# Kernel optimization log

Hardware: AMD Instinct MI355X
Metric: run time of the kernel (lower is better)

Reference implementation:

```python
"""One inference step of a hybrid flow-matching backbone (Hymba-style parallel head groups:
bidirectional RWKV-7 time mixing + chunked gMLP spatial gating, SwiGLU channel mixer, adaLN
modulation, context as an un-noised prefix sharing the trunk weights).

Inputs:
  x_prompt    (BATCH, SEQ, D_MODEL)          context tokens of new requests (group i)
  x_sample    (DEC_BATCH, DEC_SEQ, D_MODEL)  noisy latent tokens on a GRID_W-wide grid (group ii)
  state_rwkv  (DEC_BATCH, DEPTH, 2, N_HEADS_A, HEAD_A, HEAD_A) cached final context-scan states
              of group (ii) (axis 2: 0 = forward scan, 1 = backward scan; matrix S[v, k])
  c           (DEC_BATCH, D_MODEL)           conditioning vector of the latent requests
  c_ctx       (D_MODEL,)                     learned conditioning vector for context tokens
  + per-layer weights stacked on a leading DEPTH axis.
Outputs (tuple):
  y_prompt        (BATCH, SEQ, D_MODEL)          context stream after the last layer + final RMSNorm
  y_sample        (DEC_BATCH, DEC_SEQ, D_MODEL)  latent stream after the last layer + final RMSNorm
  new_state_rwkv  (BATCH, DEPTH, 2, N_HEADS_A, HEAD_A, HEAD_A) final context-scan states per layer
"""
import jax, jax.numpy as jnp
from jax import lax

D_MODEL = 2048
BATCH = 16
SEQ = 256
DEPTH = 4
DEC_BATCH = 4
DEC_SEQ = 4096

GRID_W = 64
D_MIX = D_MODEL
D_A = D_MIX // 2
HEAD_A = 64
N_HEADS_A = D_A // HEAD_A
D_B = D_MIX - D_A
N_GROUPS_B = 8
HEAD_B = D_B // N_GROUPS_B
CHUNK = 128
DECAY_LORA = 64
A_LORA = 64
GATE_LORA = 160
C_SHIFT = 3 * D_A + DECAY_LORA + A_LORA + GATE_LORA
P_IN = C_SHIFT + 2 * D_B
D_FF = -(-8 * D_MODEL // (3 * 256)) * 256
RMS_EPS = 1e-6
GN_EPS = HEAD_A * 1e-5
LN_EPS = 1e-5
F32 = jnp.float32


def _rmsnorm(x, g):
    xf = x.astype(F32)
    y = xf * lax.rsqrt(jnp.mean(xf * xf, axis=-1, keepdims=True) + RMS_EPS)
    return (y * g).astype(x.dtype)


def _shift_context(p, mu):
    prev = jnp.pad(p[:, :-1], ((0, 0), (1, 0), (0, 0)))
    nxt = jnp.pad(p[:, 1:], ((0, 0), (0, 1), (0, 0)))
    return p + mu[0] * (prev - p) + mu[1] * (nxt - p)


def _shift_grid(p, mu):
    B, T, C = p.shape
    rows = T // GRID_W
    g = p.reshape(B, rows, GRID_W, C)
    left = jnp.pad(g[:, :, :-1], ((0, 0), (0, 0), (1, 0), (0, 0)))
    right = jnp.pad(g[:, :, 1:], ((0, 0), (0, 0), (0, 1), (0, 0)))
    up = jnp.pad(g[:, :-1], ((0, 0), (1, 0), (0, 0), (0, 0)))
    down = jnp.pad(g[:, 1:], ((0, 0), (0, 1), (0, 0), (0, 0)))
    out = g + mu[0] * (left - g) + mu[1] * (right - g) + mu[2] * (up - g) + mu[3] * (down - g)
    return out.reshape(B, T, C)


def _delta_scan(r, w, k, v, aa, bb, s0, reverse):
    xs = tuple(jnp.moveaxis(t, 1, 0) for t in (r, w, k, v, aa, bb))

    def step(S, inp):
        r_t, w_t, k_t, v_t, a_t, b_t = inp
        sa = jnp.einsum('bhvk,bhk->bhv', S, a_t)
        S = S * w_t[:, :, None, :] + sa[..., None] * b_t[:, :, None, :] + v_t[..., None] * k_t[:, :, None, :]
        return S, jnp.einsum('bhvk,bhk->bhv', S, r_t)

    s_fin, ys = lax.scan(step, s0, xs, reverse=reverse)
    return jnp.moveaxis(ys, 0, 1), s_fin


def _group_norm(y, w, b):
    mean = jnp.mean(y, axis=-1, keepdims=True)
    yc = y - mean
    var = jnp.mean(yc * yc, axis=-1, keepdims=True)
    return yc * lax.rsqrt(var + GN_EPS) * w + b


def _rwkv7_bidir(p, s0, lp):
    dtype = p.dtype
    p = p.astype(F32)
    B, T, _ = p.shape
    r, k, v, wd, ad, gd = jnp.split(
        p, [D_A, 2 * D_A, 3 * D_A, 3 * D_A + DECAY_LORA, 3 * D_A + DECAY_LORA + A_LORA], axis=-1)
    heads = lambda t: t.reshape(B, T, N_HEADS_A, HEAD_A)
    kk = heads(k * lp['k_k'])
    kk = kk * lax.rsqrt(jnp.maximum(jnp.sum(kk * kk, axis=-1, keepdims=True), 1e-24))
    gate = jax.nn.sigmoid(gd) @ lp['g2']
    rh, vh = heads(r), heads(v)
    wt = jnp.tanh(wd)
    out = jnp.zeros((B, T, N_HEADS_A, HEAD_A), F32)
    finals = []
    for d in range(2):
        w_log = -jax.nn.softplus(-(lp['w0'][d] + wt @ lp['w2'][d])) - 0.5
        decay = heads(jnp.exp(-jnp.exp(w_log)))
        a = jax.nn.sigmoid(lp['a0'][d] + ad @ lp['a2'][d])
        kd = heads(k * (1.0 + (a - 1.0) * lp['k_a']))
        y, s_fin = _delta_scan(rh, decay, kd, vh, -kk, kk * heads(a),
                               s0[:, d].astype(F32), reverse=(d == 1))
        out = out + _group_norm(y, lp['gn_w'], lp['gn_b']) \
            + jnp.sum(rh * kd * lp['r_k'], axis=-1, keepdims=True) * vh
        finals.append(s_fin)
    o = (out.reshape(B, T, D_A) * gate).astype(dtype)
    return o, jnp.stack(finals, axis=1)


def _chunk_gmlp(p, lp):
    dtype = p.dtype
    B, T, _ = p.shape
    u, v = jnp.split(p, 2, axis=-1)
    v = v.astype(F32).reshape(B, T // CHUNK, CHUNK, N_GROUPS_B, HEAD_B)
    mean = jnp.mean(v, axis=-1, keepdims=True)
    vc = v - mean
    v = vc * lax.rsqrt(jnp.mean(vc * vc, axis=-1, keepdims=True) + LN_EPS) * lp['gmlp_ln_g'] + lp['gmlp_ln_b']
    s = jnp.einsum('gij,bnjgd->bnigd', lp['w_spatial'], v) + lp['b_spatial'].T[:, :, None]
    return (u * s.reshape(B, T, D_B)).astype(dtype)


def _layer(x, mod, s0, shift_fn, lp):
    sh1, sc1, g1, sh2, sc2, g2 = jnp.split(mod, 6, axis=-1)
    h = _rmsnorm(x, lp['norm1_g']) * (1.0 + sc1) + sh1
    p = h @ lp['w_in']
    o_a, s_fin = _rwkv7_bidir(shift_fn(p[..., :C_SHIFT], lp['mu_shift']), s0, lp)
    o_b = _chunk_gmlp(jax.nn.gelu(p[..., C_SHIFT:]), lp)
    x = x + g1 * (jnp.concatenate([o_a, o_b], axis=-1) @ lp['w_out'])
    h = _rmsnorm(x, lp['norm2_g']) * (1.0 + sc2) + sh2
    ff = (jax.nn.silu(h @ lp['w_ffn_gate']) * (h @ lp['w_ffn_up'])) @ lp['w_ffn_down']
    return x + g2 * ff, s_fin


def setup_inputs(seed: int = 0) -> dict:
    key = jax.random.key(seed)
    ks = jax.random.split(key, 32)
    nrm = lambda k, shape, s: jax.random.normal(k, shape, F32) * s
    L = DEPTH
    return {
        'x_prompt': nrm(ks[0], (BATCH, SEQ, D_MODEL), 1.0),
        'x_sample': nrm(ks[1], (DEC_BATCH, DEC_SEQ, D_MODEL), 1.0),
        'state_rwkv': nrm(ks[2], (DEC_BATCH, DEPTH, 2, N_HEADS_A, HEAD_A, HEAD_A), 1.0),
        'c': nrm(ks[3], (DEC_BATCH, D_MODEL), 1.0),
        'c_ctx': nrm(ks[4], (D_MODEL,), 1.0),
        'w_mod': nrm(ks[5], (L, D_MODEL, 6 * D_MODEL), 0.5 * D_MODEL ** -0.5),
        'b_mod': nrm(ks[6], (L, 6 * D_MODEL), 0.02),
        'norm1_g': 1.0 + nrm(ks[7], (L, D_MODEL), 0.05),
        'w_in': nrm(ks[8], (L, D_MODEL, P_IN), D_MODEL ** -0.5),
        'mu_shift': jax.random.uniform(ks[9], (L, 4, C_SHIFT), F32, 0.0, 0.5),
        'w0': jax.random.uniform(ks[10], (L, 2, D_A), F32, -4.0, 1.0),
        'w2': nrm(ks[11], (L, 2, DECAY_LORA, D_A), 0.5 * DECAY_LORA ** -0.5),
        'a0': nrm(ks[12], (L, 2, D_A), 0.5),
        'a2': nrm(ks[13], (L, 2, A_LORA, D_A), 0.5 * A_LORA ** -0.5),
        'g2': nrm(ks[14], (L, GATE_LORA, D_A), GATE_LORA ** -0.5),
        'k_k': 0.85 + nrm(ks[15], (L, D_A), 0.05),
        'k_a': 1.0 + nrm(ks[16], (L, D_A), 0.05),
        'r_k': nrm(ks[17], (L, N_HEADS_A, HEAD_A), 0.1),
        'gn_w': 1.0 + nrm(ks[18], (L, N_HEADS_A, HEAD_A), 0.05),
        'gn_b': nrm(ks[19], (L, N_HEADS_A, HEAD_A), 0.02),
        'gmlp_ln_g': 1.0 + nrm(ks[20], (L, N_GROUPS_B, HEAD_B), 0.05),
        'gmlp_ln_b': nrm(ks[21], (L, N_GROUPS_B, HEAD_B), 0.02),
        'w_spatial': nrm(ks[22], (L, N_GROUPS_B, CHUNK, CHUNK), CHUNK ** -0.5),
        'b_spatial': 1.0 + nrm(ks[23], (L, N_GROUPS_B, CHUNK), 0.05),
        'w_out': nrm(ks[24], (L, D_MIX, D_MODEL), D_MIX ** -0.5),
        'norm2_g': 1.0 + nrm(ks[25], (L, D_MODEL), 0.05),
        'w_ffn_gate': nrm(ks[26], (L, D_MODEL, D_FF), D_MODEL ** -0.5),
        'w_ffn_up': nrm(ks[27], (L, D_MODEL, D_FF), D_MODEL ** -0.5),
        'w_ffn_down': nrm(ks[28], (L, D_FF, D_MODEL), D_FF ** -0.5),
        'final_norm_g': 1.0 + nrm(ks[29], (D_MODEL,), 0.05),
    }


def reference(x_prompt, x_sample, state_rwkv, c, c_ctx, w_mod, b_mod, norm1_g, w_in, mu_shift,
              w0, w2, a0, a2, g2, k_k, k_a, r_k, gn_w, gn_b, gmlp_ln_g, gmlp_ln_b, w_spatial,
              b_spatial, w_out, norm2_g, w_ffn_gate, w_ffn_up, w_ffn_down, final_norm_g):
    x_ctx = x_prompt
    x_lat = x_sample
    s0_ctx = jnp.zeros((x_prompt.shape[0], 2, N_HEADS_A, HEAD_A, HEAD_A), F32)
    ctx_states = []
    for l in range(DEPTH):
        lp = {
            'norm1_g': norm1_g[l], 'w_in': w_in[l], 'mu_shift': mu_shift[l],
            'w0': w0[l], 'w2': w2[l], 'a0': a0[l], 'a2': a2[l], 'g2': g2[l],
            'k_k': k_k[l], 'k_a': k_a[l], 'r_k': r_k[l], 'gn_w': gn_w[l], 'gn_b': gn_b[l],
            'gmlp_ln_g': gmlp_ln_g[l], 'gmlp_ln_b': gmlp_ln_b[l],
            'w_spatial': w_spatial[l], 'b_spatial': b_spatial[l], 'w_out': w_out[l],
            'norm2_g': norm2_g[l], 'w_ffn_gate': w_ffn_gate[l], 'w_ffn_up': w_ffn_up[l],
            'w_ffn_down': w_ffn_down[l],
        }
        mod_ctx = (jax.nn.silu(c_ctx) @ w_mod[l] + b_mod[l])[None, None, :]
        mod_lat = (jax.nn.silu(c) @ w_mod[l] + b_mod[l])[:, None, :]
        x_ctx, s_ctx = _layer(x_ctx, mod_ctx, s0_ctx, _shift_context, lp)
        ctx_states.append(s_ctx)
        x_lat, _ = _layer(x_lat, mod_lat, state_rwkv[:, l], _shift_grid, lp)
    new_state_rwkv = jnp.stack(ctx_states, axis=1).astype(x_prompt.dtype)
    y_prompt = _rmsnorm(x_ctx, final_norm_g)
    y_sample = _rmsnorm(x_lat, final_norm_g)
    return (y_prompt, y_sample, new_state_rwkv)
```

## Files before the change

### kernel.hip

```cpp
#include <hip/hip_runtime.h>
#include <cstdio>
#include <cstdint>

#ifndef PROBE_DUP
#define PROBE_DUP -1
#endif
#ifndef PROBE_SUB
#define PROBE_SUB 0
#endif
#ifndef MK_N_LAUNCHES
#define MK_N_LAUNCHES 1
#endif

namespace pg8 {
#define PG8_LAS __attribute__((address_space(3)))
typedef unsigned short bf16_t;
typedef short bf16x8 __attribute__((ext_vector_type(8)));
typedef float f32x4 __attribute__((ext_vector_type(4)));
typedef unsigned u32x4 __attribute__((ext_vector_type(4)));
constexpr int BM = 256, BK = 64, HALF = 128, HTB = HALF * BK * 2  , STAGE_BYTES = 8 * HTB, NXCD = 8, WGM = 8;

__host__ __device__ __forceinline__ int lds_byte(int r, int c) { const int st = (r >> 4) * 2 + (c >> 5), rr = r & 15, cc = c & 31, ob = rr * 64 + cc * 2; return st * 1024 + (ob ^ (((ob >> 9) & 1) << 5)); }
__host__ __device__ __forceinline__ void stage_rc(int b, int& R, int& C) { const int st = b / 1024, sb = b % 1024, swz = sb ^ (((sb >> 9) & 1) << 5); R = (st >> 1) * 16 + swz / 64; C = (st & 1) * 32 + (swz % 64) / 2; }
__host__ __device__ __forceinline__ int perm32(int rho) { const int n = rho >> 4, i = rho & 15; return 8 * (i >> 2) + 4 * n + (i & 3); }
// ... 397 lines not shown
    constexpr int PL = I_IN + I_OUT + 2 * I_GU + I_DN;
    for (int it = gw; it < NL * PL; it += NGW) {
        const int l = it / PL; int r = it % PL;
        if (r < I_IN) { tr_item<0>(F.in[I_WIN] + (size_t)l * D * PIN, D, PIN, (bf16*)(F.ws + WS_WIN + l * SZ_WIN), scr, r, lane); continue; } r -= I_IN;
        if (r < I_OUT) { tr_item<0>(F.in[I_WOUT] + (size_t)l * D * D, D, D, (bf16*)(F.ws + WS_WOUT + l * SZ_WOUT), scr, r, lane); continue; } r -= I_OUT;
        if (r < I_GU) { tr_item<1>(F.in[I_WG] + (size_t)l * D * DFF, D, DFF, (bf16*)(F.ws + WS_WGU + l * SZ_WGU), scr, r, lane); continue; } r -= I_GU;
        if (r < I_GU) { tr_item<2>(F.in[I_WU] + (size_t)l * D * DFF, D, DFF, (bf16*)(F.ws + WS_WGU + l * SZ_WGU), scr, r, lane); continue; } r -= I_GU;
        tr_item<0>(F.in[I_WD] + (size_t)l * DFF * D, DFF, D, (bf16*)(F.ws + WS_WD + l * SZ_WD), scr, r, lane);
    }
    const int gt = bx * 512 + tid, NGT = G * 512;
    { constexpr int PADV = (PINP - PIN) * D * 2 / 16;
      for (int i = gt; i < NL * PADV; i += NGT) { const int l = i / PADV, r = i % PADV; ((u32x4*)(F.ws + WS_WIN + l * SZ_WIN + (size_t)PIN * D * 2))[r] = (u32x4){0u, 0u, 0u, 0u}; } }
    { bf16* w2t = (bf16*)(F.ws + WS_W2T); bf16* a2t = (bf16*)(F.ws + WS_A2T); bf16* g2t = (bf16*)(F.ws + WS_G2T); bf16* wsp = (bf16*)(F.ws + WS_WSP);
      for (int i = gt; i < NL * 2 * 1024 * 64; i += NGT) { const int k = i & 63, n = (i >> 6) & 1023, ld = i >> 16;
          w2t[i] = (bf16)f2bf(F.in[I_W2][((size_t)ld * 64 + k) * 1024 + n]); a2t[i] = (bf16)f2bf(F.in[I_A2][((size_t)ld * 64 + k) * 1024 + n]); }
      for (int i = gt; i < NL * 1024 * 160; i += NGT) { const int k = i % 160, n = (i / 160) & 1023, l = i / (160 * 1024);
          g2t[i] = (bf16)f2bf(F.in[I_G2][((size_t)l * 160 + k) * 1024 + n]); }
      for (int i = gt; i < NL * 8 * 128 * 128; i += NGT) wsp[i] = (bf16)f2bf(F.in[I_WSP][i]); }
    __syncthreads();
    { LAS float* sv = (LAS float*)F.lds;
      LAS float* red = (LAS float*)(F.lds + 40960);
      for (int i = tid; i < 5 * D; i += 512) { const int r = i / D, k = i % D; const float c = r == 0 ? F.in[I_CCTX][k] : F.in[I_C][(r - 1) * D + k]; sv[i] = c * fsigmoid(c); }
      __syncthreads();
      float* mod = (float*)(F.ws + WS_MOD);
      const int c4 = tid & 15, kg = tid >> 4;
      for (int item = bx; item < NL * (MODW / 64); item += G) {
          const int l = item / (MODW / 64), n0 = (item % (MODW / 64)) * 64;
          const float* W = F.in[I_WMOD] + (size_t)l * D * MODW + n0 + 4 * c4;
          f32x4 a[5];
#pragma unroll
          for (int r = 0; r < 5; ++r) a[r] = (f32x4){0.f, 0.f, 0.f, 0.f};
#pragma unroll 4
          for (int i = 0; i < 64; ++i) { const int k = i * 32 + kg; const f32x4 w = *(const f32x4*)(W + (size_t)k * MODW);
#pragma unroll
              for (int r = 0; r < 5; ++r) a[r] += w * sv[r * D + k]; }
#pragma unroll
          for (int r = 0; r < 5; ++r) *(LAS f32x4*)(red + (kg * 5 + r) * 64 + 4 * c4) = a[r];
          __syncthreads();
          if (tid < 320) { const int r = tid >> 6, n = tid & 63; float s = 0.f;
#pragma unroll 8
              for (int g = 0; g < 32; ++g) s += red[(g * 5 + r) * 64 + n];
              mod[((size_t)l * 5 + r) * MODW + n0 + n] = s + F.in[I_BMOD][(size_t)l * MODW + n0 + n]; }
          __syncthreads();
      } }
}

__device__ __forceinline__ void p_adaln(Frame& F, int l, int which, const float* xlo, const float* xhi) {
    PH_LOCALS(F); PH_LAYER(l);
    const int gw = bx * NWAVES + wave, NGW = G * NWAVES;
    const float* ng = (which == 0 ? F.in[I_N1G] : F.in[I_N2G]) + (size_t)l * D;
    const int shoff = which == 0 ? 0 : 3 * D, scoff = shoff + D;
    const float* mod = (const float*)(F.ws + WS_MOD);
    bf16* H = (bf16*)(F.ws + WS_H);
    for (int row = gw; row < M; row += NGW) {
        const float* xr = row < MCTX ? xlo + (size_t)row * D : xhi + (size_t)(row - MCTX) * D;
        const int midx = row < MCTX ? 0 : 1 + ((row - MCTX) >> 12);
        const float* md = mod + ((size_t)l * 5 + midx) * MODW;
        f32x4 v[8]; float ss = 0.f;
#pragma unroll
        for (int j = 0; j < 8; ++j) { v[j] = *(const f32x4*)(xr + 4 * lane + 256 * j); ss += (v[j].x * v[j].x + v[j].y * v[j].y) + (v[j].z * v[j].z + v[j].w * v[j].w); }
        WAVE_SUM(ss); const float rstd = 1.0f / sqrtf(ss * (1.0f / D) + RMS_EPS);
#pragma unroll
        for (int j = 0; j < 8; ++j) { const int c = 4 * lane + 256 * j;
            const f32x4 g4 = *(const f32x4*)(ng + c), sc = *(const f32x4*)(md + scoff + c), sh = *(const f32x4*)(md + shoff + c);
            const f32x4 o = v[j] * rstd * g4 * (sc + 1.0f) + sh;
            u32x2 w; w.x = pk2(o.x, o.y); w.y = pk2(o.z, o.w);
            *(u32x2*)(H + (size_t)row * D + c) = w; }
    }
}

__device__ __forceinline__ void load_shifted8(const bf16* P, const float* mu, int row, int col, float (&o)[8]) {
    float g[8]; unpack8(*(const u32x4*)(P + (size_t)row * PINP + col), g);
    float a[8];
#pragma unroll
    for (int j = 0; j < 8; ++j) a[j] = g[j];
    int nrow[4]; bool has[4]; int nn;
    if (row < MCTX) { const int t = row & 255; nn = 2; nrow[0] = row - 1; has[0] = t > 0; nrow[1] = row + 1; has[1] = t < 255; nrow[2] = row; has[2] = false; nrow[3] = row; has[3] = false; }
    else { const int t = (row - MCTX) & 4095, gc = t & 63, gr = t >> 6; nn = 4;
        nrow[0] = row - 1; has[0] = gc > 0; nrow[1] = row + 1; has[1] = gc < 63; nrow[2] = row - 64; has[2] = gr > 0; nrow[3] = row + 64; has[3] = gr < 63; }
#pragma unroll
    for (int q = 0; q < 4; ++q) {
        if (q < nn) {
            float nb[8];
            if (has[q]) unpack8(*(const u32x4*)(P + (size_t)nrow[q] * PINP + col), nb);
            else {
#pragma unroll
                for (int j = 0; j < 8; ++j) nb[j] = 0.f; }
            const f32x4 m0 = *(const f32x4*)(mu + q * CSH + col), m1 = *(const f32x4*)(mu + q * CSH + col + 4);
#pragma unroll
            for (int j = 0; j < 4; ++j) { a[j] += m0[j] * (nb[j] - g[j]); a[4 + j] += m1[j] * (nb[4 + j] - g[4 + j]); }
        }
    }
#pragma unroll
    for (int j = 0; j < 8; ++j) o[j] = a[j];
}
__device__ __forceinline__ void p_shift(Frame& F, int l) {
    PH_LOCALS(F); PH_LAYER(l);
    const bf16* P = (const bf16*)(F.ws + WS_P); bf16* PS = (bf16*)(F.ws + WS_PS); bf16* LORA = (bf16*)(F.ws + WS_LORA);
    const float* mu = F.in[I_MU] + (size_t)l * 4 * CSH;
    constexpr int CG = CSH / 8;
    const int rpw = (M + G - 1) / G, rbeg = bx * rpw, rend = (rbeg + rpw < M) ? rbeg + rpw : M;
    if (tid < CG) {
        const int col = tid * 8; const int act = (col >= 3 * DA && col < 3 * DA + LW) ? 1 : (col >= 3 * DA + LW + LAA ? 2 : 0);
        f32x4 m[4][2];
#pragma unroll
        for (int q = 0; q < 4; ++q) { m[q][0] = *(const f32x4*)(mu + q * CSH + col); m[q][1] = *(const f32x4*)(mu + q * CSH + col + 4); }
        for (int r0 = rbeg; r0 < rend; r0 += 4) {
#pragma unroll
            for (int u = 0; u < 4; ++u) { const int row = r0 + u; if (row < rend) {
                const bf16* pc = P + (size_t)row * PINP + col;
                int nrow[4]; bool has[4]; int nn;
                if (row < MCTX) { const int t = row & 255; nn = 2; nrow[0] = -1; has[0] = t > 0; nrow[1] = 1; has[1] = t < 255; nrow[2] = 0; has[2] = false; nrow[3] = 0; has[3] = false; }
                else { const int t = (row - MCTX) & 4095, gc = t & 63, gr = t >> 6; nn = 4; nrow[0] = -1; has[0] = gc > 0; nrow[1] = 1; has[1] = gc < 63; nrow[2] = -64; has[2] = gr > 0; nrow[3] = 64; has[3] = gr < 63; }
                u32x4 raw[5]; raw[0] = *(const u32x4*)pc;
#pragma unroll
                for (int q = 0; q < 4; ++q) raw[1 + q] = (q < nn && has[q]) ? *(const u32x4*)(pc + (ptrdiff_t)nrow[q] * PINP) : (u32x4){0u, 0u, 0u, 0u};
                float g[8], a[8]; unpack8(raw[0], g);
#pragma unroll
                for (int jx = 0; jx < 8; ++jx) a[jx] = g[jx];
#pragma unroll
                for (int q = 0; q < 4; ++q) if (q < nn) { float nb[8]; unpack8(raw[1 + q], nb);
#pragma unroll
                    for (int jx = 0; jx < 4; ++jx) { a[jx] += m[q][0][jx] * (nb[jx] - g[jx]); a[4 + jx] += m[q][1][jx] * (nb[4 + jx] - g[4 + jx]); } }
                if (act == 1) {
#pragma unroll
                    for (int jx = 0; jx < 8; ++jx) a[jx] = ftanh(a[jx]); }
                else if (act == 2) {
#pragma unroll
                    for (int jx = 0; jx < 8; ++jx) a[jx] = fsigmoid(a[jx]); }
                if (col >= 3 * DA) { const int cgl = (col - 3 * DA) >> 3;
                    *(u32x4*)(LORA + ((((size_t)(row >> 4) * 9 + (cgl >> 2)) * 64 + 16 * (cgl & 3) + (row & 15)) << 3)) = pack8(a); }
                else *(u32x4*)(PS + (size_t)row * CSH + col) = pack8(a); } }
        }
    }
}

#define F4Z ((f32x4){0.f, 0.f, 0.f, 0.f})
__device__ __forceinline__ u32x2 pk4(const f32x4 a) { u32x2 w; w.x = pk2(a[0], a[1]); w.y = pk2(a[2], a[3]); return w; }
#define LBAR() do { asm volatile("s_waitcnt lgkmcnt(0)" ::: "memory"); __builtin_amdgcn_s_barrier(); asm volatile("" ::: "memory"); } while (0)
constexpr int VTS = 136;
typedef short s16x4g __attribute__((ext_vector_type(4)));
__device__ __forceinline__ bf16x8 frag_tr_ld(const LAS bf16* X, int ld, int kbase, int c0, int fr, int fq) {
    const LAS bf16* p = X + (kbase + 8 * fq + (fr >> 2)) * ld + c0 + 4 * (fr & 3);
    const s16x4g lo = __builtin_amdgcn_ds_read_tr16_b64_v4i16((LAS s16x4g*)p);
    const s16x4g hi = __builtin_amdgcn_ds_read_tr16_b64_v4i16((LAS s16x4g*)(p + 4 * ld));
    return (bf16x8){lo[0], lo[1], lo[2], lo[3], hi[0], hi[1], hi[2], hi[3]};
}
__device__ __forceinline__ void p_gmlp(Frame& F, int l, int slot, int nslots) {
    PH_LOCALS(F); PH_LAYER(l); (void)bx; (void)G;
    const bf16* P = (const bf16*)(F.ws + WS_P); bf16* O = (bf16*)(F.ws + WS_O);
    const bf16* wsp = (const bf16*)(F.ws + WS_WSP) + (size_t)l * 8 * 128 * 128;
    LAS bf16* VN = (LAS bf16*)F.lds;
    LAS bf16* ST = (LAS bf16*)(F.lds + 34816);
    const int fr = lane & 15, fq = lane >> 4;
    constexpr int NIT = (M / 128) * NG;
    const int jrow = tid >> 2, q4 = tid & 3;
    u32x4 pvv[4];
#define GM_ISSUE(item_) do { const bf16* src_ = P + (size_t)(((item_) >> 3) * 128 + jrow) * PINP + CSH + DB + 128 * ((item_) & 7) + 32 * q4; \
        _Pragma("unroll") for (int i_ = 0; i_ < 4; ++i_) pvv[i_] = *(const u32x4*)(src_ + 8 * i_); } while (0)
    if (slot < 0) return;
    LBAR();
    if (slot < NIT) GM_ISSUE(slot);
    for (int item = slot; item < NIT; item += nslots) {
        const int cb = item >> 3, g = item & 7, R0 = cb * 128;
        u32x4 pu[4]; { const bf16* up = P + (size_t)(R0 + jrow) * PINP + CSH + 128 * g + 32 * q4;
#pragma unroll
            for (int i = 0; i < 4; ++i) pu[i] = *(const u32x4*)(up + 8 * i); }
        bf16x8 bw[4]; { const bf16* wa = wsp + ((size_t)g * 128 + 16 * wave + fr) * 128 + 8 * fq;
#pragma unroll
            for (int ks = 0; ks < 4; ++ks) bw[ks] = *(const bf16x8*)(wa + 32 * ks); }
        const float bsp = F.in[I_BSP][((size_t)l * 8 + g) * 128 + jrow];
        { float v[32];
#pragma unroll
          for (int i = 0; i < 4; ++i) { float f[8]; unpack8(pvv[i], f);
#pragma unroll
              for (int jj = 0; jj < 8; ++jj) v[8 * i + jj] = f[jj]; }
          float s = 0.f;
#pragma unroll
          for (int i = 0; i < 32; ++i) s += v[i];
          s += SHX(s, 1); s += SHX(s, 2);
          const float mean = s * (1.0f / 128.0f); float qq = 0.f;
#pragma unroll
          for (int i = 0; i < 32; ++i) { v[i] -= mean; qq += v[i] * v[i]; }
          qq += SHX(qq, 1); qq += SHX(qq, 2);
          const float rstd = 1.0f / sqrtf(qq * (1.0f / 128.0f) + LN_EPS);
          const float* lg = F.in[I_LNG] + ((size_t)l * 8 + g) * 128 + 32 * q4; const float* lb = F.in[I_LNB] + ((size_t)l * 8 + g) * 128 + 32 * q4;
#pragma unroll
          for (int i = 0; i < 4; ++i) { float o[8]; const f32x4 g0 = *(const f32x4*)(lg + 8 * i), g1 = *(const f32x4*)(lg + 8 * i + 4), b0 = *(const f32x4*)(lb + 8 * i), b1 = *(const f32x4*)(lb + 8 * i + 4);
#pragma unroll
              for (int jj = 0; jj < 4; ++jj) { o[jj] = v[8 * i + jj] * rstd * g0[jj] + b0[jj]; o[4 + jj] = v[8 * i + 4 + jj] * rstd * g1[jj] + b1[jj]; }
              *(LAS u32x4*)(VN + jrow * VTS + 32 * q4 + 8 * i) = pack8(o); } }
        if (item + nslots < NIT) GM_ISSUE(item + nslots);
        LBAR();
#pragma unroll
        for (int mt = 0; mt < 8; ++mt) { f32x4 acc = F4Z;
#pragma unroll
            for (int ks = 0; ks < 4; ++ks) acc = __builtin_amdgcn_mfma_f32_16x16x32_bf16(frag_tr_ld(VN, VTS, 32 * ks, 16 * mt, fr, fq), bw[ks], acc, 0, 0, 0);
            *(LAS u32x2*)(ST + (16 * wave + fr) * VTS + 16 * mt + 4 * fq) = pk4(acc); }
        LBAR();
        { bf16* op = O + (size_t)(R0 + jrow) * D + DA + 128 * g + 32 * q4;
#pragma unroll
          for (int i = 0; i < 4; ++i) { float sv[8], uv[8], o[8]; unpack8(*(const LAS u32x4*)(ST + jrow * VTS + 32 * q4 + 8 * i), sv); unpack8(pu[i], uv);
#pragma unroll
              for (int jj = 0; jj < 8; ++jj) o[jj] = uv[jj] * (sv[jj] + bsp);
              *(u32x4*)(op + 8 * i) = pack8(o); } }
    }
    LBAR();
#undef GM_ISSUE
}

constexpr int T16B = 9216, LD16 = 72, LD32 = 68;
#define SLOT(i) ((LAS bf16*)(lds + (i) * T16B))
#define SLOTF(i) ((LAS float*)(lds + (i) * T16B))
template <int NK>
__device__ __forceinline__ f32x4 tile_mm(const LAS bf16* A, int lda, const LAS bf16* B, int ldb, int fr, int fq, f32x4 acc) {
#pragma unroll
    for (int ks = 0; ks < NK; ++ks) { const bf16x8 a = *(const LAS bf16x8*)(A + fr * lda + 8 * fq + 32 * ks); const bf16x8 b = *(const LAS bf16x8*)(B + fr * ldb + 8 * fq + 32 * ks);
        acc = __builtin_amdgcn_mfma_f32_16x16x32_bf16(a, b, acc, 0, 0, 0); }
    return acc;
}
__device__ __forceinline__ void st_nat(LAS bf16* dst, int n0, int m0, int fr, int fq, const f32x4 a) { *(LAS u32x2*)(dst + (n0 + fr) * LD16 + m0 + 4 * fq) = pk4(a); }
__device__ __forceinline__ void st_rm(LAS bf16* dst, int n0, int m0, int fr, int fq, const f32x4 a) {
#pragma unroll
    for (int r = 0; r < 4; ++r) dst[(m0 + 4 * fq + r) * LD16 + n0 + fr] = (bf16)f2bf(a[r]); }
__device__ __forceinline__ f32x4 ld4bf(const LAS bf16* p) { const u32x2 w = *(const LAS u32x2*)p; return (f32x4){__uint_as_float(w.x << 16), __uint_as_float(w.x & 0xffff0000u), __uint_as_float(w.y << 16), __uint_as_float(w.y & 0xffff0000u)}; }

__device__ __forceinline__ int fm_off(int n0, int m0, int fr, int fq) { return ((((n0 >> 4) * 2 + (m0 >> 5)) * 64 + (2 * ((m0 >> 4) & 1) + (fq >> 1)) * 16 + fr) << 3) + 4 * (fq & 1); }
typedef short s16x4 __attribute__((ext_vector_type(4)));
__device__ __forceinline__ bf16x8 frag_tr(const LAS bf16* X, int kbase, int c0, int fr, int fq) {
    const LAS bf16* p = X + (kbase + 8 * fq + (fr >> 2)) * LD16 + c0 + 4 * (fr & 3);
    const s16x4 lo = __builtin_amdgcn_ds_read_tr16_b64_v4i16((LAS s16x4*)p);
    const s16x4 hi = __builtin_amdgcn_ds_read_tr16_b64_v4i16((LAS s16x4*)(p + 4 * LD16));
    return (bf16x8){lo[0], lo[1], lo[2], lo[3], hi[0], hi[1], hi[2], hi[3]};
}
__device__ __forceinline__ bf16x8 frag_rm(const LAS bf16* X, int r0, int ks, int fr, int fq) { return *(const LAS bf16x8*)(X + (r0 + fr) * LD16 + 8 * fq + 32 * ks); }
__device__ __forceinline__ f32x4 mm2(const bf16x8 (&a)[2], const bf16x8 (&b)[2], f32x4 acc) {
    acc = __builtin_amdgcn_mfma_f32_16x16x32_bf16(a[0], b[0], acc, 0, 0, 0); return __builtin_amdgcn_mfma_f32_16x16x32_bf16(a[1], b[1], acc, 0, 0, 0); }
__device__ __forceinline__ bf16x8 as_frag(const u32x4 q) { return __builtin_bit_cast(bf16x8, q); }

__device__ __forceinline__ void p_chunkA(Frame& F, int l) {
    PH_LOCALS(F); PH_LAYER(l);
// ... 288 lines not shown
__device__ __forceinline__ void p_chunkC(Frame& F, int l) {
    PH_LOCALS(F); PH_LAYER(l);
    LAS unsigned char* lds = F.lds;
    const int fr = lane & 15, fq = lane >> 4, d = wave >> 2, nb = wave & 3;
    const bf16* PS = (const bf16*)(F.ws + WS_PS); const bf16* GATE = (const bf16*)(F.ws + WS_GATE); const float* BONUS = (const float*)(F.ws + WS_BONUS);
    bf16* O = (bf16*)(F.ws + WS_O);
    constexpr int NIT = (M / 64) * NH;
    f32x4 gnw[4], gnb[4]; int hcur = -1;
    bf16x8 fa0[4][4], fb0[4]; u32x4 pv0, pg0; float pb00, pb01;
#define CC_ISSUE(item_, fa, fb, pv, pg, pb0, pb1) do { const int ci_ = (item_) >> 4, h_ = (item_) & 15; const size_t qi_ = ((size_t)ci_ * 16 + h_) * 2 + d; \
        const bf16* sc_ = (const bf16*)(F.ws + WS_SC) + qi_ * 4096 + lane * 8; const bf16* vt_ = (const bf16*)(F.ws + WS_VTG) + qi_ * 4096 + lane * 8; \
        const bf16* py_ = (const bf16*)(F.ws + WS_PYT) + qi_ * 4096 + nb * 1024 + lane * 8; const bf16* qy_ = (const bf16*)(F.ws + WS_QYT) + qi_ * 4096 + nb * 1024 + lane * 8; \
        fb[0] = *(const bf16x8*)py_; fb[1] = *(const bf16x8*)(py_ + 512); fb[2] = *(const bf16x8*)qy_; fb[3] = *(const bf16x8*)(qy_ + 512); \
        _Pragma("unroll") for (int vt4_ = 0; vt4_ < 4; ++vt4_) { fa[vt4_][0] = *(const bf16x8*)(sc_ + vt4_ * 1024); fa[vt4_][1] = *(const bf16x8*)(sc_ + vt4_ * 1024 + 512); fa[vt4_][2] = *(const bf16x8*)(vt_ + vt4_ * 1024); fa[vt4_][3] = *(const bf16x8*)(vt_ + vt4_ * 1024 + 512); } \
        const int row_ = ci_ * 64 + (tid >> 3), chn_ = 64 * h_ + (tid & 7) * 8; \
        pv = *(const u32x4*)(PS + (size_t)row_ * CSH + 2 * DA + chn_); pg = *(const u32x4*)(GATE + (size_t)row_ * DA + chn_); pb0 = BONUS[(size_t)row_ * NH + h_]; pb1 = BONUS[((size_t)M + row_) * NH + h_]; } while (0)
#define CC_BODY(item_, fa, fb, pv, pg, pb0, pb1, next_) do { const int ci = (item_) >> 4, h = (item_) & 15, R0 = ci * 64; \
        if (h != hcur) { hcur = h; _Pragma("unroll") for (int vtile = 0; vtile < 4; ++vtile) { gnw[vtile] = *(const f32x4*)(F.in[I_GNW] + (size_t)l * DA + 64 * h + 16 * vtile + 4 * fq); gnb[vtile] = *(const f32x4*)(F.in[I_GNB] + (size_t)l * DA + 64 * h + 16 * vtile + 4 * fq); } } \
        f32x4 acc[4]; float s = 0.f; \
        _Pragma("unroll") for (int vtile = 0; vtile < 4; ++vtile) { f32x4 a = F4Z; \
            _Pragma("unroll") for (int ks = 0; ks < 4; ++ks) a = __builtin_amdgcn_mfma_f32_16x16x32_bf16(fa[vtile][ks], fb[ks], a, 0, 0, 0); \
            acc[vtile] = a; s += (a[0] + a[1]) + (a[2] + a[3]); } \
        const u32x4 cv = pv, cgt = pg; const float bon = pb0 + pb1; \
        if ((next_) < NIT) CC_ISSUE((next_), fa, fb, pv, pg, pb0, pb1); \
        s += SHX(s, 16); s += SHX(s, 32); \
        const float mean = s * (1.0f / 64.0f); float qv = 0.f; \
        _Pragma("unroll") for (int vtile = 0; vtile < 4; ++vtile) { acc[vtile] = acc[vtile] - mean; const f32x4 a = acc[vtile]; qv += (a[0] * a[0] + a[1] * a[1]) + (a[2] * a[2] + a[3] * a[3]); } \
        qv += SHX(qv, 16); qv += SHX(qv, 32); \
        const float rstd = 1.0f / sqrtf(qv * (1.0f / 64.0f) + GN_EPS); \
        const int tau = 16 * nb + fr, pos = d ? 63 - tau : tau; \
        LAS float* Yd = (LAS float*)(lds + d * 17408); \
        _Pragma("unroll") for (int vtile = 0; vtile < 4; ++vtile) { const int v0 = 16 * vtile + 4 * fq; \
            *(LAS f32x4*)(Yd + pos * LD32 + v0) = acc[vtile] * rstd * gnw[vtile] + gnb[vtile]; } \
        LBAR(); \
        { const int pos2 = tid >> 3, c8 = (tid & 7) * 8, row = R0 + pos2, chn = 64 * h + c8; \
          const LAS float* Y0 = (const LAS float*)lds; const LAS float* Y1 = (const LAS float*)(lds + 17408); \
          float v[8], gt[8], o[8]; unpack8(cv, v); unpack8(cgt, gt); \
          const f32x4 y00 = *(const LAS f32x4*)(Y0 + pos2 * LD32 + c8), y01 = *(const LAS f32x4*)(Y0 + pos2 * LD32 + c8 + 4), y10 = *(const LAS f32x4*)(Y1 + pos2 * LD32 + c8), y11 = *(const LAS f32x4*)(Y1 + pos2 * LD32 + c8 + 4); \
          _Pragma("unroll") for (int j = 0; j < 4; ++j) { o[j] = (y00[j] + y10[j] + bon * v[j]) * gt[j]; o[4 + j] = (y01[j] + y11[j] + bon * v[4 + j]) * gt[4 + j]; } \
          *(u32x4*)(O + (size_t)row * D + chn) = pack8(o); } \
        LBAR(); } while (0)
    if (bx < NIT) CC_ISSUE(bx, fa0, fb0, pv0, pg0, pb00, pb01);
    for (int item = bx; item < NIT; item += G) {
        CC_BODY(item, fa0, fb0, pv0, pg0, pb00, pb01, item + G);
    }
#undef CC_BODY
#undef CC_ISSUE
}

__device__ __forceinline__ void p_final(Frame& F) {
    PH_LOCALS(F);
    const int gw = bx * NWAVES + wave, NGW = G * NWAVES;
    const float* fg = F.in[I_FNG];
    for (int row = gw; row < M; row += NGW) {
        float* xr = F.out + (size_t)row * D;
        f32x4 v[8]; float ss = 0.f;
#pragma unroll
        for (int j = 0; j < 8; ++j) { v[j] = *(const f32x4*)(xr + 4 * lane + 256 * j); ss += (v[j].x * v[j].x + v[j].y * v[j].y) + (v[j].z * v[j].z + v[j].w * v[j].w); }
        WAVE_SUM(ss); const float rstd = 1.0f / sqrtf(ss * (1.0f / D) + RMS_EPS);
#pragma unroll
        for (int j = 0; j < 8; ++j) { const int c = 4 * lane + 256 * j; *(f32x4*)(xr + c) = v[j] * rstd * *(const f32x4*)(fg + c); }
    }
}

constexpr int PH_PER_LAYER = 10, N_PHASES = 2 + NL * PH_PER_LAYER;
__global__ void __launch_bounds__(NWAVES * 64, 2) hymba_fwd(Args args) {
    extern __shared__ __attribute__((aligned(16))) unsigned char lds[];
    Frame F;
    F.lds = (LAS unsigned char*)lds;
    F.tid = threadIdx.x; F.lane = F.tid & 63; F.wave = __builtin_amdgcn_readfirstlane(F.tid >> 6);
    F.G = gridDim.x; F.bx = blockIdx.x;
    F.in = args.in; F.out = args.out; F.ws = args.ws;
    for (int u = F.tid; u < (LDS_BYTES - LDSCTL_OFF) / 4; u += NWAVES * 64) ((LAS unsigned*)(F.lds + LDSCTL_OFF))[u] = 0u;
    __syncthreads();
    volatile LAS unsigned* MISC = (volatile LAS unsigned*)(F.lds + MISC_OFF);
    unsigned* barw = (unsigned*)(F.ws + WS_CTL) + CW_BAR;
    XcdBarrier bar; bar.bar = barw; bar.x = 0; bar.st = nullptr;
    if (MK_N_LAUNCHES == 1) bar = xcd_barrier_post(barw, MISC + 8);
    const int lo = args.ph_lo, hi = args.ph_hi;
#define IN(k) (lo <= (k) && (k) < hi)
#define SEAM(k) do { if (MK_N_LAUNCHES == 1 && IN(k) && IN((k) + 1)) xcd_barrier(bar); } while (0)

    for (int rep = 0; rep < ((PROBE_DUP == 30) ? 2 : 1); ++rep)
    if (IN(0)) { p0_prologue(F); __syncthreads(); } SEAM(0);
    bf16* H = (bf16*)(F.ws + WS_H); bf16* O = (bf16*)(F.ws + WS_O); bf16* P = (bf16*)(F.ws + WS_P); bf16* HID = (bf16*)(F.ws + WS_HID);
    const float* mod = (const float*)(F.ws + WS_MOD);
    for (int l = 0; l < NL; ++l) {
        const int pb = 1 + l * PH_PER_LAYER;
        const float* xlo = l == 0 ? F.in[I_XP] : F.out; const float* xhi = l == 0 ? F.in[I_XS] : F.out + (size_t)MCTX * D;
        float* dummy = (float*)(F.ws + WS_P);
        for (int rep = 0; rep < ((PROBE_DUP == 7) ? 2 : 1); ++rep)
        if (IN(pb + 0)) { p_adaln(F, l, 0, xlo, xhi); } SEAM(pb + 0);
        for (int rep = 0; rep < ((PROBE_DUP == 1 || PROBE_DUP == 20) ? 2 : 1); ++rep)
        if (IN(pb + 1)) { pg8::Gemm g{H, (const bf16*)(F.ws + WS_WIN + l * SZ_WIN), M, PINP, D}; pg8::StaticOrder S; { int cb_ = F.bx, cg_ = F.G; asm volatile("" : "+s"(cb_), "+s"(cg_)); S.init(M, PINP, cg_, cb_, D); }
            EpiP E{P, PINP, CSH}; pg8::gemm_phase<EpiP, pg8::StaticOrder, true, true>(F.lds, g, S, E, F.wave); } SEAM(pb + 1);
        for (int rep = 0; rep < ((PROBE_DUP == 2) ? 2 : 1); ++rep)
        if (IN(pb + 2)) { p_shift(F, l); } SEAM(pb + 2);
        if (IN(pb + 3)) { for (int rep = 0; rep < ((PROBE_DUP == 3) ? 2 : 1); ++rep) p_chunkA(F, l); } SEAM(pb + 3);
        for (int rep = 0; rep < ((PROBE_DUP == 4) ? 2 : 1); ++rep)
        if (IN(pb + 4)) { p_chunkB(F, l);
            for (int rep = 0; rep < ((PROBE_DUP == 13) ? 2 : 1); ++rep) p_gmlp(F, l, F.G > 64 ? (F.bx >= 64 ? F.bx - 64 : -1) : F.bx, F.G > 64 ? F.G - 64 : F.G); } SEAM(pb + 4);
        for (int rep = 0; rep < ((PROBE_DUP == 5) ? 2 : 1); ++rep)
        if (IN(pb + 5)) { p_chunkC(F, l); } SEAM(pb + 5);
        if ((PROBE_DUP == 6 || PROBE_DUP == 20) && IN(pb + 6)) { pg8::Gemm g{O, (const bf16*)(F.ws + WS_WOUT + l * SZ_WOUT), M, D, D}; pg8::StaticOrder S; { int cb_ = F.bx, cg_ = F.G; asm volatile("" : "+s"(cb_), "+s"(cg_)); S.init(M, D, cg_, cb_, D); }
            EpiRes E{xlo, xhi, dummy, mod + (size_t)l * 5 * MODW, 2 * D}; pg8::gemm_phase<EpiRes, pg8::StaticOrder, true, true>(F.lds, g, S, E, F.wave); }
        if (IN(pb + 6)) { pg8::Gemm g{O, (const bf16*)(F.ws + WS_WOUT + l * SZ_WOUT), M, D, D}; pg8::FullRoundsOrder S; pg8::TailHalfOrder S2; { int cb_ = F.bx, cg_ = F.G; asm volatile("" : "+s"(cb_), "+s"(cg_)); S.init(M, D, cg_, cb_, D); S2.init(M, D, cg_, cb_, D); }
            EpiRes E{xlo, xhi, F.out, mod + (size_t)l * 5 * MODW, 2 * D}; pg8::gemm_phase<EpiRes, pg8::FullRoundsOrder, true, true>(F.lds, g, S, E, F.wave);
            pg8::gemm_phase<EpiRes, pg8::TailHalfOrder, true, true, true>(F.lds, g, S2, E, F.wave); } SEAM(pb + 6);
        for (int rep = 0; rep < ((PROBE_DUP == 7) ? 2 : 1); ++rep)
        if (IN(pb + 7)) { p_adaln(F, l, 1, F.out, F.out + (size_t)MCTX * D); } SEAM(pb + 7);
        for (int rep = 0; rep < ((PROBE_DUP == 8 || PROBE_DUP == 20) ? 2 : 1); ++rep)
        if (IN(pb + 8)) { pg8::Gemm g{H, (const bf16*)(F.ws + WS_WGU + l * SZ_WGU), M, NGU, D}; pg8::StaticOrder S; { int cb_ = F.bx, cg_ = F.G; asm volatile("" : "+s"(cb_), "+s"(cg_)); S.init(M, NGU, cg_, cb_, D); }
            EpiSwi E{HID, DFF}; pg8::gemm_phase<EpiSwi, pg8::StaticOrder, true, true>(F.lds, g, S, E, F.wave); } SEAM(pb + 8);
        if ((PROBE_DUP == 9 || PROBE_DUP == 20) && IN(pb + 9)) { pg8::Gemm g{HID, (const bf16*)(F.ws + WS_WD + l * SZ_WD), M, D, DFF}; pg8::StaticOrder S; { int cb_ = F.bx, cg_ = F.G; asm volatile("" : "+s"(cb_), "+s"(cg_)); S.init(M, D, cg_, cb_, DFF); }
// ... 36 lines not shown
```

Measured before the change: 10.95 ms.

## Restructure token-shift as column-sliding reuse and hoist per-row invariant loads

The grid token-shift phase now walks each grid column top to bottom. It keeps the up/current/down rows in registers so each row's neighbours are reused instead of reloaded, and it folds the mixing into a single coefficient per neighbour using packed f32x2 math. The context shift slides prev/cur/next along the sequence in the same way. Separately, adaLN switches to contiguous row ranges per wave and caches the gamma*(1+scale) and shift vectors. gMLP caches its spatial weights and LN params per group, and the final RMSNorm hoists its gain vector. The aim is fewer global loads and less redundant arithmetic, at the cost of more registers and a different work distribution (256 column tasks) in the shift phase.

```diff
diff --git a/kernel.hip b/kernel.hip
--- a/kernel.hip
+++ b/kernel.hip
@@ -473,18 +473,21 @@
     const int shoff = which == 0 ? 0 : 3 * D, scoff = shoff + D;
     const float* mod = (const float*)(F.ws + WS_MOD);
     bf16* H = (bf16*)(F.ws + WS_H);
-    for (int row = gw; row < M; row += NGW) {
+    const int rpw = (M + NGW - 1) / NGW, rbeg = gw * rpw, rend = rbeg + rpw < M ? rbeg + rpw : M;
+    f32x4 ca[8], cb[8]; int mcur = -1;
+    for (int row = rbeg; row < rend; ++row) {
         const float* xr = row < MCTX ? xlo + (size_t)row * D : xhi + (size_t)(row - MCTX) * D;
         const int midx = row < MCTX ? 0 : 1 + ((row - MCTX) >> 12);
-        const float* md = mod + ((size_t)l * 5 + midx) * MODW;
+        if (midx != mcur) { mcur = midx; const float* md = mod + ((size_t)l * 5 + midx) * MODW;
+#pragma unroll
+            for (int j = 0; j < 8; ++j) { const int c = 4 * lane + 256 * j; ca[j] = *(const f32x4*)(ng + c) * (*(const f32x4*)(md + scoff + c) + 1.0f); cb[j] = *(const f32x4*)(md + shoff + c); } }
         f32x4 v[8]; float ss = 0.f;
 #pragma unroll
         for (int j = 0; j < 8; ++j) { v[j] = *(const f32x4*)(xr + 4 * lane + 256 * j); ss += (v[j].x * v[j].x + v[j].y * v[j].y) + (v[j].z * v[j].z + v[j].w * v[j].w); }
         WAVE_SUM(ss); const float rstd = 1.0f / sqrtf(ss * (1.0f / D) + RMS_EPS);
 #pragma unroll
         for (int j = 0; j < 8; ++j) { const int c = 4 * lane + 256 * j;
-            const f32x4 g4 = *(const f32x4*)(ng + c), sc = *(const f32x4*)(md + scoff + c), sh = *(const f32x4*)(md + shoff + c);
-            const f32x4 o = v[j] * rstd * g4 * (sc + 1.0f) + sh;
+            const f32x4 o = v[j] * rstd * ca[j] + cb[j];
             u32x2 w; w.x = pk2(o.x, o.y); w.y = pk2(o.z, o.w);
             *(u32x2*)(H + (size_t)row * D + c) = w; }
     }
@@ -520,40 +523,73 @@
     const bf16* P = (const bf16*)(F.ws + WS_P); bf16* PS = (bf16*)(F.ws + WS_PS); bf16* LORA = (bf16*)(F.ws + WS_LORA);
     const float* mu = F.in[I_MU] + (size_t)l * 4 * CSH;
     constexpr int CG = CSH / 8;
-    const int rpw = (M + G - 1) / G, rbeg = bx * rpw, rend = (rbeg + rpw < M) ? rbeg + rpw : M;
-    if (tid < CG) {
-        const int col = tid * 8; const int act = (col >= 3 * DA && col < 3 * DA + LW) ? 1 : (col >= 3 * DA + LW + LAA ? 2 : 0);
-        f32x4 m[4][2];
-#pragma unroll
-        for (int q = 0; q < 4; ++q) { m[q][0] = *(const f32x4*)(mu + q * CSH + col); m[q][1] = *(const f32x4*)(mu + q * CSH + col + 4); }
-        for (int r0 = rbeg; r0 < rend; r0 += 4) {
-#pragma unroll
-            for (int u = 0; u < 4; ++u) { const int row = r0 + u; if (row < rend) {
-                const bf16* pc = P + (size_t)row * PINP + col;
-                int nrow[4]; bool has[4]; int nn;
-                if (row < MCTX) { const int t = row & 255; nn = 2; nrow[0] = -1; has[0] = t > 0; nrow[1] = 1; has[1] = t < 255; nrow[2] = 0; has[2] = false; nrow[3] = 0; has[3] = false; }
-                else { const int t = (row - MCTX) & 4095, gc = t & 63, gr = t >> 6; nn = 4; nrow[0] = -1; has[0] = gc > 0; nrow[1] = 1; has[1] = gc < 63; nrow[2] = -64; has[2] = gr > 0; nrow[3] = 64; has[3] = gr < 63; }
-                u32x4 raw[5]; raw[0] = *(const u32x4*)pc;
-#pragma unroll
-                for (int q = 0; q < 4; ++q) raw[1 + q] = (q < nn && has[q]) ? *(const u32x4*)(pc + (ptrdiff_t)nrow[q] * PINP) : (u32x4){0u, 0u, 0u, 0u};
-                float g[8], a[8]; unpack8(raw[0], g);
-#pragma unroll
-                for (int jx = 0; jx < 8; ++jx) a[jx] = g[jx];
-#pragma unroll
-                for (int q = 0; q < 4; ++q) if (q < nn) { float nb[8]; unpack8(raw[1 + q], nb);
-#pragma unroll
-                    for (int jx = 0; jx < 4; ++jx) { a[jx] += m[q][0][jx] * (nb[jx] - g[jx]); a[4 + jx] += m[q][1][jx] * (nb[4 + jx] - g[4 + jx]); } }
-                if (act == 1) {
-#pragma unroll
-                    for (int jx = 0; jx < 8; ++jx) a[jx] = ftanh(a[jx]); }
-                else if (act == 2) {
-#pragma unroll
-                    for (int jx = 0; jx < 8; ++jx) a[jx] = fsigmoid(a[jx]); }
-                if (col >= 3 * DA) { const int cgl = (col - 3 * DA) >> 3;
-                    *(u32x4*)(LORA + ((((size_t)(row >> 4) * 9 + (cgl >> 2)) * 64 + 16 * (cgl & 3) + (row & 15)) << 3)) = pack8(a); }
-                else *(u32x4*)(PS + (size_t)row * CSH + col) = pack8(a); } }
-        }
-    }
+    if (tid >= CG) return;
+    const int col = tid * 8; const int act = (col >= 3 * DA && col < 3 * DA + LW) ? 1 : (col >= 3 * DA + LW + LAA ? 2 : 0);
+    f32x2 m[4][4];
+#pragma unroll
+    for (int q = 0; q < 4; ++q) { const f32x4 a = *(const f32x4*)(mu + q * CSH + col), b = *(const f32x4*)(mu + q * CSH + col + 4); m[q][0] = (f32x2){a[0], a[1]}; m[q][1] = (f32x2){a[2], a[3]}; m[q][2] = (f32x2){b[0], b[1]}; m[q][3] = (f32x2){b[2], b[3]}; }
+#define SH_UNPK(q_, v_) do { v_[0] = (f32x2){__uint_as_float((q_).x << 16), __uint_as_float((q_).x & 0xffff0000u)}; v_[1] = (f32x2){__uint_as_float((q_).y << 16), __uint_as_float((q_).y & 0xffff0000u)}; \
+        v_[2] = (f32x2){__uint_as_float((q_).z << 16), __uint_as_float((q_).z & 0xffff0000u)}; v_[3] = (f32x2){__uint_as_float((q_).w << 16), __uint_as_float((q_).w & 0xffff0000u)}; } while (0)
+#define SH_STORE(row_, a_) do { float o_[8] = {a_[0].x, a_[0].y, a_[1].x, a_[1].y, a_[2].x, a_[2].y, a_[3].x, a_[3].y}; \
+        if (act == 1) { _Pragma("unroll") for (int jx = 0; jx < 8; ++jx) o_[jx] = ftanh(o_[jx]); } else if (act == 2) { _Pragma("unroll") for (int jx = 0; jx < 8; ++jx) o_[jx] = fsigmoid(o_[jx]); } \
+        if (col >= 3 * DA) { const int cgl = (col - 3 * DA) >> 3; *(u32x4*)(LORA + ((((size_t)((row_) >> 4) * 9 + (cgl >> 2)) * 64 + 16 * (cgl & 3) + ((row_) & 15)) << 3)) = pack8(o_); } \
+        else *(u32x4*)(PS + (size_t)(row_) * CSH + col) = pack8(o_); } while (0)
+    const u32x4 Z4 = (u32x4){0u, 0u, 0u, 0u};
+    { f32x2 c0[4];
+#pragma unroll
+      for (int e = 0; e < 4; ++e) c0[e] = (f32x2){1.f, 1.f} - ((m[0][e] + m[1][e]) + (m[2][e] + m[3][e]));
+      for (int u = bx; u < 256; u += G) {
+          const int gc = u & 63; const bf16* pc = P + ((size_t)MCTX + (size_t)(u >> 6) * 4096 + gc) * PINP + col;
+          const int rowb = MCTX + (u >> 6) * 4096 + gc;
+          u32x4 up = Z4, cur = *(const u32x4*)pc;
+          for (int g0 = 0; g0 < 64; g0 += 4) {
+              u32x4 dn[4], lf[4], rt[4];
+#pragma unroll
+              for (int i = 0; i < 4; ++i) { const int gr = g0 + i; const bf16* pr = pc + (size_t)gr * 64 * PINP;
+                  dn[i] = gr < 63 ? *(const u32x4*)(pr + (size_t)64 * PINP) : Z4; lf[i] = gc > 0 ? *(const u32x4*)(pr - PINP) : Z4; rt[i] = gc < 63 ? *(const u32x4*)(pr + PINP) : Z4; }
+#pragma unroll
+              for (int i = 0; i < 4; ++i) { f32x2 g[4], a[4], nb[4]; SH_UNPK(cur, g);
+#pragma unroll
+                  for (int e = 0; e < 4; ++e) a[e] = c0[e] * g[e];
+                  SH_UNPK(lf[i], nb);
+#pragma unroll
+                  for (int e = 0; e < 4; ++e) a[e] += m[0][e] * nb[e];
+                  SH_UNPK(rt[i], nb);
+#pragma unroll
+                  for (int e = 0; e < 4; ++e) a[e] += m[1][e] * nb[e];
+                  SH_UNPK(up, nb);
+#pragma unroll
+                  for (int e = 0; e < 4; ++e) a[e] += m[2][e] * nb[e];
+                  SH_UNPK(dn[i], nb);
+#pragma unroll
+                  for (int e = 0; e < 4; ++e) a[e] += m[3][e] * nb[e];
+                  const int row = rowb + (g0 + i) * 64; SH_STORE(row, a);
+                  up = cur; cur = dn[i]; }
+          }
+      } }
+    { f32x2 c0[4];
+#pragma unroll
+      for (int e = 0; e < 4; ++e) c0[e] = (f32x2){1.f, 1.f} - (m[0][e] + m[1][e]);
+      const int rpw = (MCTX + G - 1) / G, rbeg = bx * rpw, rend = rbeg + rpw < MCTX ? rbeg + rpw : MCTX;
+      if (rbeg < rend) {
+          const bf16* pc = P + (size_t)rbeg * PINP + col;
+          u32x4 prev = (rbeg & 255) ? *(const u32x4*)(pc - PINP) : Z4, cur = *(const u32x4*)pc;
+          for (int row = rbeg; row < rend; ++row) { const bf16* pr = P + (size_t)row * PINP + col;
+              const u32x4 nxt = (row & 255) != 255 ? *(const u32x4*)(pr + PINP) : Z4;
+              f32x2 g[4], a[4], nb[4]; SH_UNPK(cur, g);
+#pragma unroll
+              for (int e = 0; e < 4; ++e) a[e] = c0[e] * g[e];
+              SH_UNPK(prev, nb);
+#pragma unroll
+              for (int e = 0; e < 4; ++e) a[e] += m[0][e] * nb[e];
+              SH_UNPK(nxt, nb);
+#pragma unroll
+              for (int e = 0; e < 4; ++e) a[e] += m[1][e] * nb[e];
+              SH_STORE(row, a);
+              prev = (row & 255) != 255 ? cur : Z4; cur = ((row & 255) != 255 || row + 1 >= rend) ? nxt : *(const u32x4*)(pr + PINP); }
+      } }
+#undef SH_UNPK
+#undef SH_STORE
 }
 
 #define F4Z ((f32x4){0.f, 0.f, 0.f, 0.f})
@@ -576,7 +612,7 @@
     const int fr = lane & 15, fq = lane >> 4;
     constexpr int NIT = (M / 128) * NG;
     const int jrow = tid >> 2, q4 = tid & 3;
-    u32x4 pvv[4];
+    u32x4 pvv[4]; f32x4 lgv[8], lbv[8]; bf16x8 bw[4]; float bsp = 0.f; int gcur = -1;
 #define GM_ISSUE(item_) do { const bf16* src_ = P + (size_t)(((item_) >> 3) * 128 + jrow) * PINP + CSH + DB + 128 * ((item_) & 7) + 32 * q4; \
         _Pragma("unroll") for (int i_ = 0; i_ < 4; ++i_) pvv[i_] = *(const u32x4*)(src_ + 8 * i_); } while (0)
     if (slot < 0) return;
@@ -587,10 +623,13 @@
         u32x4 pu[4]; { const bf16* up = P + (size_t)(R0 + jrow) * PINP + CSH + 128 * g + 32 * q4;
 #pragma unroll
             for (int i = 0; i < 4; ++i) pu[i] = *(const u32x4*)(up + 8 * i); }
-        bf16x8 bw[4]; { const bf16* wa = wsp + ((size_t)g * 128 + 16 * wave + fr) * 128 + 8 * fq;
-#pragma unroll
-            for (int ks = 0; ks < 4; ++ks) bw[ks] = *(const bf16x8*)(wa + 32 * ks); }
-        const float bsp = F.in[I_BSP][((size_t)l * 8 + g) * 128 + jrow];
+        if (g != gcur) { gcur = g; const bf16* wa = wsp + ((size_t)g * 128 + 16 * wave + fr) * 128 + 8 * fq;
+#pragma unroll
+            for (int ks = 0; ks < 4; ++ks) bw[ks] = *(const bf16x8*)(wa + 32 * ks);
+            bsp = F.in[I_BSP][((size_t)l * 8 + g) * 128 + jrow];
+            const float* lg = F.in[I_LNG] + ((size_t)l * 8 + g) * 128 + 32 * q4; const float* lb = F.in[I_LNB] + ((size_t)l * 8 + g) * 128 + 32 * q4;
+#pragma unroll
+            for (int i = 0; i < 8; ++i) { lgv[i] = *(const f32x4*)(lg + 4 * i); lbv[i] = *(const f32x4*)(lb + 4 * i); } }
         { float v[32];
 #pragma unroll
           for (int i = 0; i < 4; ++i) { float f[8]; unpack8(pvv[i], f);
@@ -605,9 +644,8 @@
           for (int i = 0; i < 32; ++i) { v[i] -= mean; qq += v[i] * v[i]; }
           qq += SHX(qq, 1); qq += SHX(qq, 2);
           const float rstd = 1.0f / sqrtf(qq * (1.0f / 128.0f) + LN_EPS);
-          const float* lg = F.in[I_LNG] + ((size_t)l * 8 + g) * 128 + 32 * q4; const float* lb = F.in[I_LNB] + ((size_t)l * 8 + g) * 128 + 32 * q4;
-#pragma unroll
-          for (int i = 0; i < 4; ++i) { float o[8]; const f32x4 g0 = *(const f32x4*)(lg + 8 * i), g1 = *(const f32x4*)(lg + 8 * i + 4), b0 = *(const f32x4*)(lb + 8 * i), b1 = *(const f32x4*)(lb + 8 * i + 4);
+#pragma unroll
+          for (int i = 0; i < 4; ++i) { float o[8]; const f32x4 g0 = lgv[2 * i], g1 = lgv[2 * i + 1], b0 = lbv[2 * i], b1 = lbv[2 * i + 1];
 #pragma unroll
               for (int jj = 0; jj < 4; ++jj) { o[jj] = v[8 * i + jj] * rstd * g0[jj] + b0[jj]; o[4 + jj] = v[8 * i + 4 + jj] * rstd * g1[jj] + b1[jj]; }
               *(LAS u32x4*)(VN + jrow * VTS + 32 * q4 + 8 * i) = pack8(o); } }
@@ -1002,6 +1040,9 @@
     PH_LOCALS(F);
     const int gw = bx * NWAVES + wave, NGW = G * NWAVES;
     const float* fg = F.in[I_FNG];
+    f32x4 fgv[8];
+#pragma unroll
+    for (int j = 0; j < 8; ++j) fgv[j] = *(const f32x4*)(fg + 4 * lane + 256 * j);
     for (int row = gw; row < M; row += NGW) {
         float* xr = F.out + (size_t)row * D;
         f32x4 v[8]; float ss = 0.f;
@@ -1009,7 +1050,7 @@
         for (int j = 0; j < 8; ++j) { v[j] = *(const f32x4*)(xr + 4 * lane + 256 * j); ss += (v[j].x * v[j].x + v[j].y * v[j].y) + (v[j].z * v[j].z + v[j].w * v[j].w); }
         WAVE_SUM(ss); const float rstd = 1.0f / sqrtf(ss * (1.0f / D) + RMS_EPS);
 #pragma unroll
-        for (int j = 0; j < 8; ++j) { const int c = 4 * lane + 256 * j; *(f32x4*)(xr + c) = v[j] * rstd * *(const f32x4*)(fg + c); }
+        for (int j = 0; j < 8; ++j) { const int c = 4 * lane + 256 * j; *(f32x4*)(xr + c) = v[j] * rstd * fgv[j]; }
     }
 }
 
```

After: 10.76 ms. About the same (-1.7%).
